# Optimization experiments

Measured on AMD Instinct MI355X. Metric: run time of the kernel, lower is better.

Reference implementation:

```python
import math
import jax, jax.numpy as jnp
from jax import lax

D_MODEL = 1024
BATCH = 32
SEQ = 2048
DEPTH = 2

HEAD_DIM = 64
A_WIDTH = 3 * D_MODEL // 8
HY_WIDTH = D_MODEL // 4
C_WIDTH = D_MODEL - A_WIDTH - HY_WIDTH
MIX_WIDTH = A_WIDTH + HY_WIDTH + C_WIDTH
A_HEADS = A_WIDTH // HEAD_DIM
DILATED_PATTERNS = ((128, 1), (512, 4), (2048, 16))
C_Q_HEADS = C_WIDTH // HEAD_DIM
C_GROUP = 3
C_KV_HEADS = C_Q_HEADS // C_GROUP
C_KV_WIDTH = C_KV_HEADS * HEAD_DIM
Q_BLOCK = 128
GRID_W = 64
ROPE_THETA = 10000.0
HY_ORDER = 2
HY_BANDS = 16
HY_EMB = 1 + 2 * HY_BANDS
HY_HIDDEN = 64
D_FF = 11 * D_MODEL // 4
EPS = 1e-6

A_Q0 = 0
A_K0 = A_Q0 + A_WIDTH
A_V0 = A_K0 + A_WIDTH
HY_0 = A_V0 + A_WIDTH
C_Q0 = HY_0 + (HY_ORDER + 1) * HY_WIDTH
C_K0 = C_Q0 + C_WIDTH
C_V0 = C_K0 + C_KV_WIDTH
PROJ_WIDTH = C_V0 + C_KV_WIDTH


F32 = jnp.float32


def rms_norm(x, g):
    xf = x.astype(F32)
    y = xf * lax.rsqrt(jnp.mean(xf * xf, axis=-1, keepdims=True) + EPS)
    return (y * g.astype(F32)).astype(x.dtype)


def rope_angles(pos, dim):
    freqs = ROPE_THETA ** (-jnp.arange(0, dim, 2, dtype=F32) / dim)
    ang = pos.astype(F32)[:, None] * freqs[None, :]
    return jnp.cos(ang), jnp.sin(ang)


def apply_rope(x, cos, sin):
    xf = x.astype(F32)
    half = x.shape[-1] // 2
    x1, x2 = xf[..., :half], xf[..., half:]
    c, s = cos[None, :, None, :], sin[None, :, None, :]
    return jnp.concatenate([x1 * c - x2 * s, x2 * c + x1 * s], axis=-1).astype(x.dtype)


def axial_rope(x, rows, cols):
    half = x.shape[-1] // 2
    cr, sr = rope_angles(rows, half)
    cc, sc = rope_angles(cols, half)
    return jnp.concatenate([apply_rope(x[..., :half], cr, sr), apply_rope(x[..., half:], cc, sc)], axis=-1)


def dwconv3(x, w, b):
    xp = jnp.pad(x, ((0, 0), (1, 1), (0, 0)))
    return xp[:, :-2] * w[0] + xp[:, 1:-1] * w[1] + xp[:, 2:] * w[2] + b


def dilated_branch(q, k, v, dilation, n_side):
    B, S, H, E = q.shape
    Ls = S // dilation
    blk = n_side
    nb = -(-Ls // blk)
    Lp = nb * blk

    def regroup(a):
        return a.reshape(B, Ls, dilation, H, E).transpose(0, 2, 3, 1, 4)

    qs = jnp.pad(regroup(q), ((0, 0), (0, 0), (0, 0), (0, Lp - Ls), (0, 0))).reshape(B, dilation, H, nb, blk, E)

    def windows(a):
        ap = jnp.pad(regroup(a), ((0, 0), (0, 0), (0, 0), (blk, Lp - Ls + blk), (0, 0)))
        ap = ap.reshape(B, dilation, H, nb + 2, blk, E)
        return jnp.concatenate([ap[:, :, :, :-2], ap[:, :, :, 1:-1], ap[:, :, :, 2:]], axis=4)

    kw, vw = windows(k), windows(v)
    qi = jnp.arange(nb)[:, None, None] * blk + jnp.arange(blk)[None, :, None]
    ki = jnp.arange(nb)[:, None, None] * blk - blk + jnp.arange(3 * blk)[None, None, :]
    valid = (jnp.abs(qi - ki) <= n_side) & (ki >= 0) & (ki < Ls)

    s = jnp.einsum('bdhnqe,bdhnke->bdhnqk', qs, kw).astype(F32) * (E ** -0.5)
    s = jnp.where(valid, s, -1e30)
    m = jnp.max(s, axis=-1, keepdims=True)
    p = jnp.exp(s - m)
    l = jnp.sum(p, axis=-1, keepdims=True)
    o = jnp.einsum('bdhnqk,bdhnke->bdhnqe', (p / l).astype(v.dtype), vw)
    lse = (m + jnp.log(l))[..., 0]

    o = o.reshape(B, dilation, H, Lp, E)[:, :, :, :Ls].transpose(0, 3, 1, 2, 4).reshape(B, S, H, E)
    lse = lse.reshape(B, dilation, H, Lp)[:, :, :, :Ls].transpose(0, 3, 1, 2).reshape(B, S, H)
    return o, lse


def dilated_attention(q, k, v):
    outs, lses = [], []
    for window, dilation in DILATED_PATTERNS:
        o, lse = dilated_branch(q, k, v, dilation, (window // 2) // dilation)
        outs.append(o)
        lses.append(lse)
    w = jax.nn.softmax(jnp.stack(lses, axis=0), axis=0)
    o = jnp.sum(w[..., None] * jnp.stack(outs, axis=0).astype(F32), axis=0)
    return o.astype(q.dtype)


def hyena_filters(L, w1, b1, freq, w2, b2, w3, decay):
    t = jnp.linspace(0.0, 1.0, L, dtype=F32)[:, None]
    bands = jnp.linspace(1e-4, HY_BANDS - 1, HY_BANDS, dtype=F32)
    ang = 2.0 * math.pi * bands[None, :] * jnp.arange(L, dtype=F32)[:, None] / L
    z = jnp.concatenate([t, jnp.cos(ang), -jnp.sin(ang)], axis=-1)
    freq = freq.astype(F32)
    h = jnp.sin(freq[0] * (z @ w1.astype(F32) + b1.astype(F32)))
    h = jnp.sin(freq[1] * (h @ w2.astype(F32) + b2.astype(F32)))
    h = (h @ w3.astype(F32)).reshape(L, HY_ORDER, 2, HY_WIDTH)
    h = h * jnp.exp(-t[:, :, None, None] * decay.astype(F32)[None])
    hf, hb = h[:, :, 0], h[:, :, 1]
    kc = jnp.concatenate([hf, jnp.zeros((1, HY_ORDER, HY_WIDTH), F32), hb[1:][::-1]], axis=0)
    kc = kc / jnp.sum(jnp.abs(kc), axis=0, keepdims=True)
    return jnp.fft.rfft(kc, axis=0)


def fftconv(u, kf, dbias):
    L = u.shape[1]
    uf = u.astype(F32)
    U = jnp.fft.rfft(uf, n=2 * L, axis=1)
    y = jnp.fft.irfft(U * kf[None], n=2 * L, axis=1)[:, :L]
    return (y + uf * dbias.astype(F32)).astype(u.dtype)


def hyena_mixer(p, conv_w, conv_b, w1, b1, freq, w2, b2, w3, decay, dbias):
    S = p.shape[1]
    u = dwconv3(p, conv_w, conv_b)
    v = u[..., :HY_WIDTH]
    x1 = u[..., HY_WIDTH:2 * HY_WIDTH]
    x2 = u[..., 2 * HY_WIDTH:]
    kf = hyena_filters(S, w1, b1, freq, w2, b2, w3, decay)
    z = x1 * fftconv(v, kf[:, 0], dbias[0])
    return x2 * fftconv(z, kf[:, 1], dbias[1])


def axial_gqa(q, k, v, g_q, g_k):
    B, S, _, E = q.shape
    q = rms_norm(q, g_q)
    k = rms_norm(k, g_k)
    ROWS = S // GRID_W
    rows = jnp.repeat(jnp.arange(ROWS), GRID_W)
    cols = jnp.tile(jnp.arange(GRID_W), ROWS)
    q = axial_rope(q, rows, cols)
    k = axial_rope(k, rows, cols)
    nq = S // Q_BLOCK
    qb = q.reshape(B, nq, Q_BLOCK, C_KV_HEADS, C_GROUP, E).transpose(1, 0, 2, 3, 4, 5)
    scale = E ** -0.5

    def attend(qblk):
        s = jnp.einsum('bqgre,bkge->bgrqk', qblk, k).astype(F32) * scale
        pr = jax.nn.softmax(s, axis=-1)
        return jnp.einsum('bgrqk,bkge->bqgre', pr.astype(v.dtype), v)

    o = lax.map(attend, qb)
    return o.transpose(1, 0, 2, 3, 4, 5).reshape(B, S, C_WIDTH)


def conv_geglu(h, w_gate, w_up, conv_w, conv_b, w_down):
    gate = dwconv3(h @ w_gate, conv_w, conv_b)
    return (jax.nn.gelu(gate, approximate=True) * (h @ w_up)) @ w_down


def setup_inputs(seed: int = 0) -> dict:
    key = jax.random.key(seed)
    ks = jax.random.split(key, 32)

    def nrm(k, shape, scale):
        return jax.random.normal(k, shape, F32) * scale

    def gain(k, shape):
        return 1.0 + 0.05 * jax.random.normal(k, shape, F32)

    L_ = DEPTH
    base_decay = jnp.abs(jnp.linspace(math.log(1e-2) / 1.5, math.log(1e-2) / 0.3, HY_WIDTH, dtype=F32))
    hy_decay = base_decay[None, None, None, :] * (1.0 + 0.05 * jax.random.normal(ks[17], (L_, HY_ORDER, 2, HY_WIDTH), F32))
    return {
        "x": jax.random.normal(ks[0], (BATCH, SEQ, D_MODEL), F32),
        "g_mix_pre": gain(ks[1], (L_, D_MODEL)),
        "g_mix_post": gain(ks[2], (L_, D_MODEL)),
        "g_ffn_pre": gain(ks[3], (L_, D_MODEL)),
        "g_ffn_post": gain(ks[4], (L_, D_MODEL)),
        "w_in": nrm(ks[5], (L_, D_MODEL, PROJ_WIDTH), D_MODEL ** -0.5),
        "w_out": nrm(ks[6], (L_, MIX_WIDTH, D_MODEL), MIX_WIDTH ** -0.5),
        "g_q": gain(ks[7], (L_, HEAD_DIM)),
        "g_k": gain(ks[8], (L_, HEAD_DIM)),
        "hy_conv_w": nrm(ks[9], (L_, 3, (HY_ORDER + 1) * HY_WIDTH), 3 ** -0.5),
        "hy_conv_b": nrm(ks[10], (L_, (HY_ORDER + 1) * HY_WIDTH), 0.02),
        "hy_w1": nrm(ks[11], (L_, HY_EMB, HY_HIDDEN), HY_EMB ** -0.5),
        "hy_b1": nrm(ks[12], (L_, HY_HIDDEN), 0.02),
        "hy_freq": gain(ks[13], (L_, 2, HY_HIDDEN)),
        "hy_w2": nrm(ks[14], (L_, HY_HIDDEN, HY_HIDDEN), HY_HIDDEN ** -0.5),
        "hy_b2": nrm(ks[15], (L_, HY_HIDDEN), 0.02),
        "hy_w3": nrm(ks[16], (L_, HY_HIDDEN, HY_ORDER * 2 * HY_WIDTH), HY_HIDDEN ** -0.5),
        "hy_decay": hy_decay,
        "hy_d": nrm(ks[18], (L_, HY_ORDER, HY_WIDTH), 0.1),
        "ffn_w_gate": nrm(ks[19], (L_, D_MODEL, D_FF), D_MODEL ** -0.5),
        "ffn_w_up": nrm(ks[20], (L_, D_MODEL, D_FF), D_MODEL ** -0.5),
        "ffn_conv_w": nrm(ks[21], (L_, 3, D_FF), 3 ** -0.5),
        "ffn_conv_b": nrm(ks[22], (L_, D_FF), 0.02),
        "ffn_w_down": nrm(ks[23], (L_, D_FF, D_MODEL), D_FF ** -0.5),
    }


def reference(x, g_mix_pre, g_mix_post, g_ffn_pre, g_ffn_post, w_in, w_out, g_q, g_k,
              hy_conv_w, hy_conv_b, hy_w1, hy_b1, hy_freq, hy_w2, hy_b2, hy_w3, hy_decay, hy_d,
              ffn_w_gate, ffn_w_up, ffn_conv_w, ffn_conv_b, ffn_w_down):
    B, S, _ = x.shape
    cos1, sin1 = rope_angles(jnp.arange(S), HEAD_DIM)
    for i in range(DEPTH):
        h = rms_norm(x, g_mix_pre[i])
        p = h @ w_in[i]
        qa = apply_rope(p[..., A_Q0:A_K0].reshape(B, S, A_HEADS, HEAD_DIM), cos1, sin1)
        ka = apply_rope(p[..., A_K0:A_V0].reshape(B, S, A_HEADS, HEAD_DIM), cos1, sin1)
        va = p[..., A_V0:HY_0].reshape(B, S, A_HEADS, HEAD_DIM)
        out_a = dilated_attention(qa, ka, va).reshape(B, S, A_WIDTH)
        out_b = hyena_mixer(p[..., HY_0:C_Q0], hy_conv_w[i], hy_conv_b[i], hy_w1[i], hy_b1[i],
                            hy_freq[i], hy_w2[i], hy_b2[i], hy_w3[i], hy_decay[i], hy_d[i])
        qc = p[..., C_Q0:C_K0].reshape(B, S, C_Q_HEADS, HEAD_DIM)
        kc = p[..., C_K0:C_V0].reshape(B, S, C_KV_HEADS, HEAD_DIM)
        vc = p[..., C_V0:PROJ_WIDTH].reshape(B, S, C_KV_HEADS, HEAD_DIM)
        out_c = axial_gqa(qc, kc, vc, g_q[i], g_k[i])
        mix = jnp.concatenate([out_a, out_b, out_c], axis=-1) @ w_out[i]
        x = x + rms_norm(mix, g_mix_post[i])
        h = rms_norm(x, g_ffn_pre[i])
        f = conv_geglu(h, ffn_w_gate[i], ffn_w_up[i], ffn_conv_w[i], ffn_conv_b[i], ffn_w_down[i])
        x = x + rms_norm(f, g_ffn_post[i])
    return x
```

## Files before the change

kernel.hip:

```cpp
#include <hip/hip_runtime.h>
#include <hip/hip_cooperative_groups.h>
#include <cstdio>
namespace cg = cooperative_groups;

#ifndef NPH
#define NPH 15
#endif
#ifndef REPM
#define REPM 0
#endif
#define NREP(bit) ((REPM & (bit)) ? 2 : 1)
#ifndef MK_COOP
#define MK_COOP 1
#endif

#define LAS __attribute__((address_space(3)))
typedef unsigned short bf16_t;
typedef short bf16x8 __attribute__((ext_vector_type(8)));
typedef short bf16x4 __attribute__((ext_vector_type(4)));
typedef float f32x4 __attribute__((ext_vector_type(4)));
typedef float f32x16 __attribute__((ext_vector_type(16)));
typedef unsigned u32x4 __attribute__((ext_vector_type(4)));
typedef unsigned u32x2 __attribute__((ext_vector_type(2)));

// ... 322 lines not shown
                }
            }
        }
    }
};

__device__ __forceinline__ int colmap_in(int R) {
    const int T = R >> 8, rt = R & 255, bj = rt >> 7, wc = (rt >> 5) & 3, n = (rt >> 4) & 1, fq = (rt >> 2) & 3, j = rt & 3;
    const int ch = 4 * T + wc;
    const int l = (ch >= 30 && ch < 38) ? (32 * bj + 16 * n + 4 * fq + j) : (32 * bj + 8 * fq + 4 * n + j);
    return 64 * ch + l;
}
template <int MODE>
__device__ __forceinline__ void transpose_item(const Args& a, int layer, int item, LAS float* scr, int lane) {
    constexpr int K = (MODE == 3) ? FF : DM;
    constexpr int NP = (MODE == 0) ? PW : (MODE == 2 ? 2 * FF : DM);
    constexpr int N = (MODE == 0) ? PW : (MODE == 2 ? FF : DM);
    const int nblk = NP / 32, kb = item / nblk, nb = item % nblk, k0 = 64 * kb, n0 = 32 * nb;
    const int R = n0 + (lane & 31);
    const float* src; int col;
    if (MODE == 0) { src = a.in[5] + (size_t)layer * DM * PW; col = colmap_in(R); }
    else if (MODE == 1) { src = a.in[6] + (size_t)layer * DM * DM; col = (R & ~31) + 8 * ((R >> 2) & 3) + 4 * ((R >> 4) & 1) + (R & 3); }
    else if (MODE == 2) {
        const int T = R >> 8, rt = R & 255, bj = rt >> 7, wc = (rt >> 5) & 3, n = (rt >> 4) & 1, fq = (rt >> 2) & 3, j = rt & 3;
        col = 128 * T + 32 * wc + 8 * fq + 4 * n + j; src = (bj ? a.in[20] : a.in[19]) + (size_t)layer * DM * FF;
    } else { src = a.in[23] + (size_t)layer * FF * DM; col = (R & ~31) + 8 * ((R >> 2) & 3) + 4 * ((R >> 4) & 1) + (R & 3); }
    bf16_t* WT = (bf16_t*)(a.ws + (MODE == 0 ? WS_WIN : MODE == 1 ? WS_WOUT : MODE == 2 ? WS_WGU : WS_WDN)) + (size_t)layer * NP * K;
#pragma unroll 8
    for (int i = 0; i < 32; ++i) { const int kk = 2 * i + (lane >> 5); scr[kk * 33 + (lane & 31)] = src[(size_t)(k0 + kk) * N + col]; }
    asm volatile("s_waitcnt lgkmcnt(0)" ::: "memory");
    const int c = lane & 7;
#pragma unroll
    for (int j = 0; j < 4; ++j) {
        const int n = (lane >> 3) + 8 * j; const LAS float* s = scr + (8 * c) * 33 + n;
        u32x4 o; o.x = pk2(s[0 * 33], s[1 * 33]); o.y = pk2(s[2 * 33], s[3 * 33]); o.z = pk2(s[4 * 33], s[5 * 33]); o.w = pk2(s[6 * 33], s[7 * 33]);
        *(u32x4*)(WT + (size_t)(n0 + n) * K + k0 + 8 * c) = o;
    }
    asm volatile("s_waitcnt lgkmcnt(0)" ::: "memory");
}

__device__ __forceinline__ void norm_row(const float* xrow, const float* g, bf16_t* orow, int lane) {
    f32x4 v[4]; float s = 0.f;
#pragma unroll
    for (int j = 0; j < 4; ++j) { v[j] = *(const f32x4*)(xrow + 4 * lane + 256 * j); s += (v[j][0] * v[j][0] + v[j][1] * v[j][1]) + (v[j][2] * v[j][2] + v[j][3] * v[j][3]); }
    const float rstd = rsqrtf(wave_sum(s) * (1.0f / DM) + EPS);
#pragma unroll
    for (int j = 0; j < 4; ++j) {
        const f32x4 gg = *(const f32x4*)(g + 4 * lane + 256 * j); const f32x4 y = v[j] * rstd * gg;
        u32x2 w; w.x = pk2(y[0], y[1]); w.y = pk2(y[2], y[3]); *(u32x2*)(orow + 4 * lane + 256 * j) = w;
    }
}

__device__ __forceinline__ void hyena_raw(const Args& a, int L, int t, LAS float* scr, int lane) {
    const float tl = (float)t * (1.0f / 2047.0f);
    if (lane < 33) {
        float z;
        if (lane == 0) z = tl;
        else {
            const int k = (lane - 1) & 15;
            const float band = 1e-4f + (float)k * ((15.0f - 1e-4f) / 15.0f);
            const float ang = 2.0f * 3.14159265358979323846f * band * (float)t / 2048.0f;
            z = (lane <= 16) ? cosf(ang) : -sinf(ang);
        }
        scr[lane] = z;
    }
    asm volatile("s_waitcnt lgkmcnt(0)" ::: "memory");
    const float* w1 = a.in[11] + L * 33 * 64; const float* b1 = a.in[12] + L * 64; const float* fr = a.in[13] + L * 128;
    const float* w2 = a.in[14] + L * 64 * 64; const float* b2 = a.in[15] + L * 64; const float* w3 = a.in[16] + (size_t)L * 64 * 1024; const float* dec = a.in[17] + L * 1024;
    float h = b1[lane];
    {
        float wv[33];
#pragma unroll
        for (int j = 0; j < 33; ++j) wv[j] = w1[j * 64 + lane];
#pragma unroll
        for (int j = 0; j < 33; ++j) h += scr[j] * wv[j];
    }
    h = sinf(fr[lane] * h);
    scr[64 + lane] = h;
    asm volatile("s_waitcnt lgkmcnt(0)" ::: "memory");
    float h2 = b2[lane];
#pragma unroll 1
    for (int k0 = 0; k0 < 64; k0 += 32) {
        float wv[32];
#pragma unroll
        for (int k = 0; k < 32; ++k) wv[k] = w2[(k0 + k) * 64 + lane];
#pragma unroll
        for (int k = 0; k < 32; ++k) h2 += scr[64 + k0 + k] * wv[k];
    }
    h2 = sinf(fr[64 + lane] * h2);
    scr[128 + lane] = h2;
    asm volatile("s_waitcnt lgkmcnt(0)" ::: "memory");
    float* raw = (float*)(a.ws + WS_HRAW) + ((size_t)L * 2048 + t) * 1024;
    float o[16];
#pragma unroll
    for (int mth = 0; mth < 16; ++mth) o[mth] = 0.f;
#pragma unroll 1
    for (int k0 = 0; k0 < 64; k0 += 4) {
        float wv[4][16];
#pragma unroll
        for (int k = 0; k < 4; ++k)
#pragma unroll
            for (int mth = 0; mth < 16; ++mth) wv[k][mth] = w3[(k0 + k) * 1024 + lane + 64 * mth];
#pragma unroll
        for (int k = 0; k < 4; ++k) { const float hk = scr[128 + k0 + k];
#pragma unroll
            for (int mth = 0; mth < 16; ++mth) o[mth] += hk * wv[k][mth]; }
    }
#pragma unroll
    for (int mth = 0; mth < 16; ++mth) { const int idx = lane + 64 * mth; raw[idx] = o[mth] * expf(-tl * dec[idx]); }
    asm volatile("s_waitcnt lgkmcnt(0)" ::: "memory");
}

__device__ __forceinline__ void phase0(const Args& a, LAS unsigned char* lds) {
    const int tid = tidx(), wid = tid >> 6, lane = tid & 63;
    const int gw = blockIdx.x * 8 + wid, NGW = gridDim.x * 8;
    LAS float* scr = (LAS float*)(lds + wid * 16384);
    for (int i = blockIdx.x * 512 + tid; i < 2048 * 32 + 64 * 16; i += gridDim.x * 512) {
        if (i < 2048 * 32) {
            const int s = i >> 5, d = i & 31; const double f = pow(10000.0, -(double)d / 32.0), ang = (double)s * f;
            ((float*)(a.ws + WS_RAC))[i] = (float)cos(ang); ((float*)(a.ws + WS_RAS))[i] = (float)sin(ang);
        } else {
            const int k = i - 2048 * 32, p = k >> 4, d = k & 15; const double f = pow(10000.0, -(double)d / 16.0), ang = (double)p * f;
            ((float*)(a.ws + WS_RCC))[k] = (float)cos(ang); ((float*)(a.ws + WS_RCS))[k] = (float)sin(ang);
        }
    }
    constexpr int I0 = 16 * 80, I1 = 16 * 32, I2 = 16 * 176, I3 = 44 * 32, IL = I0 + I1 + I2 + I3;
    for (int it = gw; it < 2 * IL; it += NGW) {
        const int layer = it / IL; int r = it % IL;
        if (r < I0) { transpose_item<0>(a, layer, r, scr, lane); continue; } r -= I0;
        if (r < I1) { transpose_item<1>(a, layer, r, scr, lane); continue; } r -= I1;
        if (r < I2) { transpose_item<2>(a, layer, r, scr, lane); continue; } r -= I2;
        transpose_item<3>(a, layer, r, scr, lane);
    }
    for (int it = gw; it < 2 * 2048; it += NGW) hyena_raw(a, it >> 11, it & 2047, scr, lane);
    for (int r = gw * 32; r < MTOK; r += NGW * 32) {
#pragma unroll 1
        for (int k = 0; k < 32; k += 4) {
            f32x4 v[4][4];
#pragma unroll
            for (int u = 0; u < 4; ++u)
#pragma unroll
                for (int j = 0; j < 4; ++j) v[u][j] = *(const f32x4*)(a.in[0] + (size_t)(r + k + u) * DM + 4 * lane + 256 * j);
#pragma unroll
            for (int u = 0; u < 4; ++u) {
                float s = 0.f;
#pragma unroll
                for (int j = 0; j < 4; ++j) s += (v[u][j][0] * v[u][j][0] + v[u][j][1] * v[u][j][1]) + (v[u][j][2] * v[u][j][2] + v[u][j][3] * v[u][j][3]);
                const float rstd = rsqrtf(wave_sum(s) * (1.0f / DM) + EPS);
                bf16_t* orow = (bf16_t*)(a.ws + WS_H) + (size_t)(r + k + u) * DM;
#pragma unroll
                for (int j = 0; j < 4; ++j) { const f32x4 gg = *(const f32x4*)(a.in[1] + 4 * lane + 256 * j); const f32x4 y = v[u][j] * rstd * gg; u32x2 w; w.x = pk2(y[0], y[1]); w.y = pk2(y[2], y[3]); *(u32x2*)(orow + 4 * lane + 256 * j) = w; }
            }
        }
    }
}

__device__ __forceinline__ void gload32(u32x4 (&r)[4], const unsigned char* ubase, unsigned pitch, int lane) {
#pragma unroll
    for (int i = 0; i < 4; ++i) { const unsigned rr = (unsigned)(lane >> 3) + 8u * i; r[i] = *(const u32x4*)(ubase + rr * pitch + (unsigned)(lane & 7) * 16u); }
}
template <bool SWZ>
__device__ __forceinline__ void lwrite32(LAS unsigned char* dst, const u32x4 (&r)[4], int lane) {
#pragma unroll
    for (int i = 0; i < 4; ++i) { const int rr = (lane >> 3) + 8 * i; const int pc = SWZ ? ((lane & 7) ^ ((rr >> 1) & 7)) : (lane & 7); *(LAS u32x4*)(dst + rr * 128 + pc * 16) = r[i]; }
}
__device__ __forceinline__ void load_kf(LAS const unsigned char* kb, bf16x8 (&kf)[4], int lane) {
    const int kl = lane & 31, h = lane >> 5;
#pragma unroll
    for (int s = 0; s < 4; ++s) { const int pc = (2 * s + h) ^ ((kl >> 1) & 7); kf[s] = *(const LAS bf16x8*)(kb + kl * 128 + pc * 16); }
}
__device__ __forceinline__ void load_vf(LAS const unsigned char* vb, bf16x8 (&vf)[2][2], int lane) {
    const int h = lane >> 5, i16 = lane & 15, q = i16 >> 2, p = i16 & 3, dbase = ((lane >> 4) & 1) * 16;
#pragma unroll
    for (int s2 = 0; s2 < 2; ++s2)
#pragma unroll
        for (int dt = 0; dt < 2; ++dt) {
            const int key = 16 * s2 + 4 * h + q, d0 = 32 * dt + dbase + 4 * p;
            const bf16x4 lo = __builtin_amdgcn_ds_read_tr16_b64_v4i16((LAS bf16x4*)(vb + key * 128 + d0 * 2));
            const bf16x4 hi = __builtin_amdgcn_ds_read_tr16_b64_v4i16((LAS bf16x4*)(vb + (key + 8) * 128 + d0 * 2));
            vf[s2][dt] = (bf16x8){lo[0], lo[1], lo[2], lo[3], hi[0], hi[1], hi[2], hi[3]};
        }
}
template <bool KLDS>
__device__ __forceinline__ void attn_step(const bf16x8 (&kf)[4], LAS const unsigned char* kb, const bf16x8 (&vf)[2][2], const bf16x8 (&qf)[4], f32x16& o0, f32x16& o1, float& m, float& l, int lane, int maskmode) {
    const int ql = lane & 31, h = lane >> 5;
    f32x16 S;
#pragma unroll
    for (int i = 0; i < 16; ++i) S[i] = 0.f;
#pragma unroll
    for (int s = 0; s < 4; ++s) {
        if (KLDS) { const int pc = (2 * s + h) ^ ((ql >> 1) & 7); const bf16x8 k1 = *(const LAS bf16x8*)(kb + ql * 128 + pc * 16); S = __builtin_amdgcn_mfma_f32_32x32x16_bf16(k1, qf[s], S, 0, 0, 0); }
        else S = __builtin_amdgcn_mfma_f32_32x32x16_bf16(kf[s], qf[s], S, 0, 0, 0);
    }
    if (maskmode) {
#pragma unroll
        for (int i = 0; i < 16; ++i) { const int kr = (i & 3) + 8 * (i >> 2) + 4 * h; const bool ok = (maskmode == 1) ? (kr >= ql) : (kr <= ql); S[i] = ok ? S[i] : -1e30f; }
    }
    float tm = S[0];
#pragma unroll
    for (int i = 1; i < 16; ++i) tm = fmaxf(tm, S[i]);
    tm = fmaxf(tm, __shfl_xor(tm, 32));
    const float mn = fmaxf(m, tm), al = fexp2(m - mn); m = mn;
    float ps = 0.f;
#pragma unroll
    for (int i = 0; i < 16; ++i) { S[i] = fexp2(S[i] - mn); ps += S[i]; }
    l = l * al + ps;
#pragma unroll
    for (int i = 0; i < 16; ++i) { o0[i] *= al; o1[i] *= al; }
    bf16x8 pf[2];
#pragma unroll
    for (int s2 = 0; s2 < 2; ++s2) {
        u32x4 w; w.x = pk2n(S[8 * s2 + 0], S[8 * s2 + 1]); w.y = pk2n(S[8 * s2 + 2], S[8 * s2 + 3]); w.z = pk2n(S[8 * s2 + 4], S[8 * s2 + 5]); w.w = pk2n(S[8 * s2 + 6], S[8 * s2 + 7]);
        pf[s2] = __builtin_bit_cast(bf16x8, w);
    }
#pragma unroll
    for (int s2 = 0; s2 < 2; ++s2) {
        o0 = __builtin_amdgcn_mfma_f32_32x32x16_bf16(vf[s2][0], pf[s2], o0, 0, 0, 0);
        o1 = __builtin_amdgcn_mfma_f32_32x32x16_bf16(vf[s2][1], pf[s2], o1, 0, 0, 0);
    }
}

__device__ __forceinline__ void attnA_unit(const Args& a, int unit, LAS unsigned char* lds) {
    const int tid = tidx(), wid = __builtin_amdgcn_readfirstlane(tid >> 6), lane = tid & 63, ql = lane & 31, h = lane >> 5;
    const int b = unit / 24, rem = unit % 24, hh = rem >> 2, blk = rem & 3;
    const bf16_t* P = (const bf16_t*)(a.ws + WS_P);
    bf16_t* OA = (bf16_t*)(a.ws + OFF_OA); float* LSE = (float*)(a.ws + OFF_LSE); bf16_t* MIX = (bf16_t*)(a.ws + WS_MIX);
    LAS unsigned char* wl = lds + wid * 8192;
    const unsigned char* kbase = (const unsigned char*)(P + (size_t)b * SEQ * PW + 384 + 64 * hh);
    const unsigned char* vbase = (const unsigned char*)(P + (size_t)b * SEQ * PW + 768 + 64 * hh);
#pragma unroll 1
    for (int pidx = 0; pidx < 3; ++pidx) {
        const int dl = (pidx == 0) ? 1 : (pidx == 1 ? 4 : 16), Ls = SEQ / dl;
        if (pidx == 2) { __syncthreads(); }
#pragma unroll 1
        for (int e = 0; e < 2; ++e) {
            const int qt = 2 * wid + e, r = qt % dl, i0 = (512 * blk) / dl + 32 * (qt / dl);
            const int tq = dl * (i0 + ql) + r;
            bf16x8 qf[4];
            { const bf16_t* qp = P + ((size_t)b * SEQ + tq) * PW + 64 * hh + 8 * h;
#pragma unroll
              for (int s = 0; s < 4; ++s) qf[s] = *(const bf16x8*)(qp + 16 * s); }
            f32x16 o0, o1;
#pragma unroll
            for (int i = 0; i < 16; ++i) { o0[i] = 0.f; o1[i] = 0.f; }
            float m = -1e30f, l = 0.f;
            int kt0 = 0, kt1 = 4;
            if (i0 - 64 < 0) kt0 = (i0 - 32 < 0) ? 2 : 1;
            if (i0 + 64 >= Ls) kt1 = (i0 + 32 >= Ls) ? 2 : 3;
            const unsigned pitch = (unsigned)dl * (PW * 2);
            u32x4 pk[4], pv[4];
            { const size_t ro = (size_t)(dl * (i0 - 64 + 32 * kt0) + r) * (PW * 2); gload32(pk, kbase + ro, pitch, lane); gload32(pv, vbase + ro, pitch, lane); }
#pragma unroll 1
            for (int kt = kt0; kt <= kt1; ++kt) {
                asm volatile("" ::: "memory");
                lwrite32<true>(wl, pk, lane); lwrite32<false>(wl + 4096, pv, lane);
                if (kt < kt1) { const size_t ro = (size_t)(dl * (i0 - 64 + 32 * (kt + 1)) + r) * (PW * 2); gload32(pk, kbase + ro, pitch, lane); gload32(pv, vbase + ro, pitch, lane); }
                asm volatile("s_waitcnt lgkmcnt(0)" ::: "memory");
                bf16x8 kf[4], vf[2][2];
                load_kf(wl, kf, lane); load_vf(wl + 4096, vf, lane);
                attn_step<false>(kf, wl, vf, qf, o0, o1, m, l, lane, kt == 0 ? 1 : (kt == 4 ? 2 : 0));
                asm volatile("" ::: "memory");
            }
            const float lt = l + __shfl_xor(l, 32);
            const float inv = 1.0f / lt, lse = m + __builtin_amdgcn_logf(lt);
            const size_t tokg = (size_t)b * SEQ + tq;
            if (pidx < 2) {
                bf16_t* op = OA + ((size_t)pidx * MTOK + tokg) * 384 + 64 * hh;
#pragma unroll
                for (int dt = 0; dt < 2; ++dt)
#pragma unroll
                    for (int g = 0; g < 4; ++g) {
                        const f32x16& o = dt ? o1 : o0;
                        u32x2 w; w.x = pk2(o[4 * g] * inv, o[4 * g + 1] * inv); w.y = pk2(o[4 * g + 2] * inv, o[4 * g + 3] * inv);
                        *(u32x2*)(op + 32 * dt + 8 * g + 4 * h) = w;
                    }
                if (h == 0) LSE[((size_t)pidx * MTOK + tokg) * 6 + hh] = lse;
            } else {
                const float l1 = LSE[tokg * 6 + hh], l2 = LSE[((size_t)MTOK + tokg) * 6 + hh];
                const float mx = fmaxf(lse, fmaxf(l1, l2));
                const float w1 = fexp2(l1 - mx), w2 = fexp2(l2 - mx), w3 = fexp2(lse - mx);
                const float wi = 1.0f / (w1 + w2 + w3);
                const float c1 = w1 * wi, c2 = w2 * wi, c3 = w3 * wi * inv;
                const bf16_t* p1 = OA + tokg * 384 + 64 * hh; const bf16_t* p2 = OA + ((size_t)MTOK + tokg) * 384 + 64 * hh;
                bf16_t* op = MIX + tokg * DM + 64 * hh;
#pragma unroll
                for (int dt = 0; dt < 2; ++dt)
#pragma unroll
                    for (int g = 0; g < 4; ++g) {
                        const f32x16& o = dt ? o1 : o0;
                        const int d = 32 * dt + 8 * g + 4 * h;
                        const u32x2 a1 = *(const u32x2*)(p1 + d), a2 = *(const u32x2*)(p2 + d);
                        const float r0 = c1 * bflo(a1.x) + c2 * bflo(a2.x) + c3 * o[4 * g], r1 = c1 * bfhi(a1.x) + c2 * bfhi(a2.x) + c3 * o[4 * g + 1];
                        const float r2 = c1 * bflo(a1.y) + c2 * bflo(a2.y) + c3 * o[4 * g + 2], r3 = c1 * bfhi(a1.y) + c2 * bfhi(a2.y) + c3 * o[4 * g + 3];
                        u32x2 w; w.x = pk2(r0, r1); w.y = pk2(r2, r3);
                        *(u32x2*)(op + d) = w;
                    }
            }
        }
    }
}

__device__ __forceinline__ void attnC_unit(const Args& a, int unit, LAS unsigned char* lds) {
    const int tid = tidx(), wid = __builtin_amdgcn_readfirstlane(tid >> 6), lane = tid & 63, ql = lane & 31, h = lane >> 5;
    const int b = unit / 48, rem = unit % 48, hq = rem >> 3, qb = rem & 7, g = hq / 3;
    const int tq = 256 * qb + 32 * wid + ql;
    const bf16_t* P = (const bf16_t*)(a.ws + WS_P);
    bf16_t* MIX = (bf16_t*)(a.ws + WS_MIX);
    const int srow = tid >> 3, sch = tid & 7;
    const unsigned char* kg = (const unsigned char*)(P + ((size_t)b * SEQ + srow) * PW + CK0 + 64 * g) + sch * 16;
    const unsigned char* vg = (const unsigned char*)(P + ((size_t)b * SEQ + srow) * PW + CV0 + 64 * g) + sch * 16;
    const int kwo = srow * 128 + ((sch ^ ((srow >> 1) & 7)) * 16), vwo = 8192 + srow * 128 + sch * 16;
    const size_t tokg = (size_t)b * SEQ + tq;
    bf16x8 qf[4];
    { const bf16_t* qp = P + tokg * PW + CQ0 + 64 * hq + 8 * h;
#pragma unroll
      for (int s = 0; s < 4; ++s) qf[s] = *(const bf16x8*)(qp + 16 * s); }
    f32x16 o0, o1; float m = -1e30f, l = 0.f;
#pragma unroll
    for (int i = 0; i < 16; ++i) { o0[i] = 0.f; o1[i] = 0.f; }
    constexpr size_t TSTEP = (size_t)64 * PW * 2;
    u32x4 rk = *(const u32x4*)kg, rv = *(const u32x4*)vg;
    __syncthreads();
    *(LAS u32x4*)(lds + kwo) = rk; *(LAS u32x4*)(lds + vwo) = rv;
    rk = *(const u32x4*)(kg + TSTEP); rv = *(const u32x4*)(vg + TSTEP);
    __syncthreads();
#pragma unroll 1
    for (int kt = 0; kt < 32; ++kt) {
        LAS unsigned char* cur = lds + (kt & 1) * 16384;
        LAS unsigned char* nxt = lds + ((kt + 1) & 1) * 16384;
        if (kt + 1 < 32) { *(LAS u32x4*)(nxt + kwo) = rk; *(LAS u32x4*)(nxt + vwo) = rv; }
        if (kt + 2 < 32) { rk = *(const u32x4*)(kg + (size_t)(kt + 2) * TSTEP); rv = *(const u32x4*)(vg + (size_t)(kt + 2) * TSTEP); }
#pragma unroll
        for (int j = 0; j < 2; ++j) {
            bf16x8 kf[4], vf[2][2];
            load_kf(cur + j * 4096, kf, lane); load_vf(cur + 8192 + j * 4096, vf, lane);
            attn_step<false>(kf, cur, vf, qf, o0, o1, m, l, lane, 0);
        }
        __syncthreads();
    }
    const float lt = l + __shfl_xor(l, 32), inv = 1.0f / lt;
    bf16_t* op = MIX + tokg * DM + 640 + 64 * hq;
#pragma unroll
    for (int dt = 0; dt < 2; ++dt)
#pragma unroll
        for (int gg = 0; gg < 4; ++gg) {
            const f32x16& oo = dt ? o1 : o0;
            u32x2 w; w.x = pk2(oo[4 * gg] * inv, oo[4 * gg + 1] * inv); w.y = pk2(oo[4 * gg + 2] * inv, oo[4 * gg + 3] * inv);
            *(u32x2*)(op + 32 * dt + 8 * gg + 4 * h) = w;
        }
}

constexpr int HY_CP = 8192 + 16;
__device__ __forceinline__ void hy_filter(const Args& a, int L, int order, int c, LAS unsigned char* lds) {
    const int tid = tidx();
    LAS float* tmp = (LAS float*)(lds + 66048);
    LAS float* red = (LAS float*)(lds + 66048 + 16384);
    const float* raw = (const float*)(a.ws + WS_HRAW) + (size_t)L * 2048 * 1024 + order * 512 + c;
    float s = 0.f;
    for (int i = tid; i < 4096; i += 512) {
        float v;
        if (i < 2048) v = raw[(size_t)i * 1024];
        else if (i == 2048) v = 0.f;
        else v = raw[(size_t)(4096 - i) * 1024 + 256];
        tmp[i] = v; s += fabsf(v);
    }
    s = wave_sum(s);
    if ((tid & 63) == 0) red[tid >> 6] = s;
    __syncthreads();
    float tot = 0.f;
#pragma unroll
    for (int w = 0; w < 8; ++w) tot += red[w];
    const float inv = 1.0f / tot;
    for (int i = tid; i < 8 * 4096; i += 512) {
        const int q = i >> 12, x = i & 4095;
        const float v = tmp[(q - x) & 4095] * inv;
        *(LAS bf16_t*)(lds + q * HY_CP + x * 2) = (bf16_t)(pk2(v, 0.f) & 0xffffu);
    }
    __syncthreads();
}
template <int EPI>
__device__ __forceinline__ void hy_conv(const Args& a, int L, int c, const bf16_t* U, LAS unsigned char* lds) {
    const int tid = tidx(), wid = tid >> 6, lane = tid & 63, n = lane & 31, h = lane >> 5;
    const bf16_t* UC = (const bf16_t*)(a.ws + OFF_UC);
    bf16_t* Z = (bf16_t*)(a.ws + OFF_Z) + (size_t)c * MTOK;
    bf16_t* MIX = (bf16_t*)(a.ws + WS_MIX);
    const float dbias = a.in[18][L * 512 + EPI * 256 + c];
    const bf16_t* urow = U + (size_t)n * SEQ + 8 * h;
    LAS const unsigned char* fbase = lds + (n & 7) * HY_CP;
    const int foff = 8 * h - (n & ~7);
#pragma unroll 1
    for (int blk = 0; blk < 2; ++blk) {
        const int tb = 8 * wid + 4 * blk;
        f32x16 acc[4];
#pragma unroll
        for (int tt = 0; tt < 4; ++tt)
#pragma unroll
            for (int i = 0; i < 16; ++i) acc[tt][i] = 0.f;
        bf16x8 an[4];
#pragma unroll
        for (int k = 0; k < 4; ++k) an[k] = *(const bf16x8*)(urow + 16 * k);
#pragma unroll 1
        for (int s0 = 0; s0 < SEQ; s0 += 64) {
            bf16x8 ac[4];
#pragma unroll
            for (int k = 0; k < 4; ++k) ac[k] = an[k];
            if (s0 + 64 < SEQ) {
#pragma unroll
                for (int k = 0; k < 4; ++k) an[k] = *(const bf16x8*)(urow + s0 + 64 + 16 * k);
            }
            bf16x8 bfr[10];
            const int D0 = s0 - 32 * tb + foff;
#pragma unroll
            for (int d = 0; d < 10; ++d) { const int x = (D0 + 16 * (d - 6)) & 4095; bfr[d] = *(const LAS bf16x8*)(fbase + x * 2); }
            __builtin_amdgcn_sched_barrier(0);
#pragma unroll
            for (int k = 0; k < 4; ++k)
#pragma unroll
                for (int tt = 0; tt < 4; ++tt) acc[tt] = __builtin_amdgcn_mfma_f32_32x32x16_bf16(ac[k], bfr[k - 2 * tt + 6], acc[tt], 0, 0, 0);
            __builtin_amdgcn_sched_barrier(0);
        }
#pragma unroll
        for (int tt = 0; tt < 4; ++tt)
#pragma unroll
            for (int i = 0; i < 16; ++i) {
                const int bb = (i & 3) + 8 * (i >> 2) + 4 * h, t = 32 * (tb + tt) + n;
                const size_t tok = (size_t)bb * SEQ + t;
                if (EPI == 0) {
                    const float v = bf2f(UC[(size_t)c * MTOK + tok]), x1 = bf2f(UC[((size_t)256 + c) * MTOK + tok]);
                    const float z = x1 * (acc[tt][i] + dbias * v);
                    Z[tok] = (bf16_t)(pk2(z, 0.f) & 0xffffu);
                } else {
                    const float zz = bf2f(Z[tok]), x2 = bf2f(UC[((size_t)512 + c) * MTOK + tok]);
                    const float o = x2 * (acc[tt][i] + dbias * zz);
                    MIX[tok * DM + 384 + c] = (bf16_t)(pk2(o, 0.f) & 0xffffu);
                }
            }
    }
}
__device__ __forceinline__ void hyena_unit(const Args& a, int L, int c, LAS unsigned char* lds) {
    const int tid = tidx();
    const bf16_t* UT = (const bf16_t*)(a.ws + OFF_UT);
    bf16_t* UC = (bf16_t*)(a.ws + OFF_UC);
    const float* cwp = a.in[9] + L * 3 * 768; const float* cbp = a.in[10] + L * 768;
#pragma unroll 1
    for (int k3 = 0; k3 < 3; ++k3) {
        const int hc = 256 * k3 + c;
        const float w0 = cwp[hc], w1 = cwp[768 + hc], w2 = cwp[1536 + hc], bb = cbp[hc];
        const bf16_t* src = UT + (size_t)hc * MTOK; bf16_t* dst = UC + (size_t)hc * MTOK;
        for (int ck = tid; ck < MTOK / 8; ck += 512) {
            const int t0 = ck * 8, s = t0 & 2047;
            const u32x4 v = *(const u32x4*)(src + t0);
            float x[10];
            x[0] = (s == 0) ? 0.f : bf2f(src[t0 - 1]);
            x[1] = bflo(v.x); x[2] = bfhi(v.x); x[3] = bflo(v.y); x[4] = bfhi(v.y); x[5] = bflo(v.z); x[6] = bfhi(v.z); x[7] = bflo(v.w); x[8] = bfhi(v.w);
            x[9] = (s == 2040) ? 0.f : bf2f(src[t0 + 8]);
            float y[8];
#pragma unroll
            for (int j = 0; j < 8; ++j) y[j] = w0 * x[j] + w1 * x[j + 1] + w2 * x[j + 2] + bb;
            u32x4 o; o.x = pk2(y[0], y[1]); o.y = pk2(y[2], y[3]); o.z = pk2(y[4], y[5]); o.w = pk2(y[6], y[7]);
            *(u32x4*)(dst + t0) = o;
        }
    }
    __syncthreads();
    hy_filter(a, L, 0, c, lds);
    hy_conv<0>(a, L, c, UC + (size_t)c * MTOK, lds);
    __syncthreads();
    hy_filter(a, L, 1, c, lds);
    hy_conv<1>(a, L, c, (const bf16_t*)(a.ws + OFF_Z) + (size_t)c * MTOK, lds);
    __syncthreads();
}

__device__ __forceinline__ void row_pass(const bf16_t* F, const float* xold, float* xnew, const float* gpost, const float* gnext, bf16_t* H, int G, int c) {
    const int tid = tidx(), wid = tid >> 6; int lane = tid & 63; asm volatile("" : "+v"(lane));
    f32x4 gp[4], gn[4];
#pragma unroll
    for (int j = 0; j < 4; ++j) { gp[j] = *(const f32x4*)(gpost + 4 * lane + 256 * j); gn[j] = gnext ? *(const f32x4*)(gnext + 4 * lane + 256 * j) : (f32x4){0.f, 0.f, 0.f, 0.f}; }
    for (int rb = (c * 8 + wid) * 32; rb < MTOK; rb += G * 8 * 32) {
#pragma unroll 1
        for (int k = 0; k < 32; k += 4) {
            u32x2 fw[4][4]; f32x4 x[4][4];
#pragma unroll
            for (int u = 0; u < 4; ++u) {
                const size_t ro = (size_t)(rb + k + u) * DM + 4 * lane;
#pragma unroll
                for (int j = 0; j < 4; ++j) { fw[u][j] = *(const u32x2*)(F + ro + 256 * j); x[u][j] = *(const f32x4*)(xold + ro + 256 * j); }
            }
#pragma unroll
            for (int u = 0; u < 4; ++u) {
                const size_t ro = (size_t)(rb + k + u) * DM + 4 * lane;
                f32x4 f[4]; float s = 0.f;
#pragma unroll
                for (int j = 0; j < 4; ++j) { f[j] = (f32x4){bflo(fw[u][j].x), bfhi(fw[u][j].x), bflo(fw[u][j].y), bfhi(fw[u][j].y)}; s += (f[j][0] * f[j][0] + f[j][1] * f[j][1]) + (f[j][2] * f[j][2] + f[j][3] * f[j][3]); }
                const float rstd = rsqrtf(wave_sum(s) * (1.0f / DM) + EPS);
                float s2 = 0.f;
#pragma unroll
                for (int j = 0; j < 4; ++j) { x[u][j] = x[u][j] + f[j] * rstd * gp[j]; *(f32x4*)(xnew + ro + 256 * j) = x[u][j]; s2 += (x[u][j][0] * x[u][j][0] + x[u][j][1] * x[u][j][1]) + (x[u][j][2] * x[u][j][2] + x[u][j][3] * x[u][j][3]); }
                if (gnext) {
                    const float rstd2 = rsqrtf(wave_sum(s2) * (1.0f / DM) + EPS);
#pragma unroll
                    for (int j = 0; j < 4; ++j) { const f32x4 y = x[u][j] * rstd2 * gn[j]; u32x2 w; w.x = pk2(y[0], y[1]); w.y = pk2(y[2], y[3]); *(u32x2*)(H + ro + 256 * j) = w; }
                }
            }
        }
    }
}

__device__ __forceinline__ void ffn_fixup(const Args& a, int L, int panel) {
    const float* EP = (const float*)(a.ws + OFF_EP); const float* EG = (const float*)(a.ws + OFF_EG); const float* EU = (const float*)(a.ws + OFF_EU);
    bf16_t* ACT = (bf16_t*)(a.ws + WS_P);
    const float* cw = a.in[21] + (size_t)L * 3 * FF;
    int tid0 = tidx(); asm volatile("" : "+v"(tid0));
    for (int i = tid0; i < 8 * FF; i += 512) {
        const int e = i / FF, c = i % FF, gi = 4 * panel + (e >> 1), side = e & 1;
        const int row = 64 * gi + (side ? 63 : 0);
        const size_t eo = ((size_t)gi * 2 + side) * FF + c;
        float nb = 0.f, w;
        if (side == 0) { w = cw[c]; if ((row & 2047) != 0) nb = EG[((size_t)(gi - 1) * 2 + 1) * FF + c]; }
        else { w = cw[2 * FF + c]; if ((row & 2047) != 2047) nb = EG[((size_t)(gi + 1) * 2) * FF + c]; }
        const float pre = EP[eo] + w * nb;
        const float act = gelu_tanh(pre) * EU[eo];
        ACT[(size_t)row * FF + c] = (bf16_t)(pk2(act, 0.f) & 0xffffu);
    }
}

__device__ __forceinline__ void run_phase(const Args& a0, int ph, LAS unsigned char* lds) {
    Args a = a0;
#pragma unroll
    for (int i = 0; i < 24; ++i) { const __attribute__((address_space(1))) float* p = (const __attribute__((address_space(1))) float*)a0.in[i]; asm volatile("" : "+s"(p)); a.in[i] = (const float*)p; }
    { __attribute__((address_space(1))) float* p = (__attribute__((address_space(1))) float*)a0.out; asm volatile("" : "+s"(p)); a.out = (float*)p; }
    { __attribute__((address_space(1))) unsigned char* p = (__attribute__((address_space(1))) unsigned char*)a0.ws; asm volatile("" : "+s"(p)); a.ws = (unsigned char*)p; }
    int G = gridDim.x, c = blockIdx.x; asm volatile("" : "+s"(G), "+s"(c));
#ifndef PHM
#define PHM 63
#endif
    if (ph == 0) { for (int rep = 0; rep < NREP(32); ++rep) { phase0(a, lds); __syncthreads(); } return; }
    const int L = (ph - 1) / 7, sub = (ph - 1) % 7;
    bf16_t* H = (bf16_t*)(a.ws + WS_H);
    bf16_t* Fb = (bf16_t*)(a.ws + WS_F);
    if (sub == 0) {
        pg8::Gemm g{H, (const bf16_t*)(a.ws + WS_WIN) + (size_t)L * PW * DM, MTOK, PW, DM};
        pg8::StaticOrder S; S.init(MTOK, PW, G, c);
        EpiIn E{(bf16_t*)(a.ws + WS_P), (bf16_t*)(a.ws + OFF_UT), (const float*)(a.ws + WS_RAC), (const float*)(a.ws + WS_RAS), (const float*)(a.ws + WS_RCC), (const float*)(a.ws + WS_RCS),
                a.in[7] + L * 64, a.in[8] + L * 64, lds + 131072};
        for (int rep = 0; rep < NREP(8); ++rep) pg8::gemm_phase(lds, g, S, E);
    } else if (sub == 1) {
        for (int rep = 0; rep < NREP(1); ++rep) for (int ch = c; ch < 256; ch += G) hyena_unit(a, L, ch, lds);
        for (int rep = 0; rep < NREP(2); ++rep) for (int u = c; u < 1536; u += G) attnC_unit(a, u, lds);
        for (int rep = 0; rep < NREP(4); ++rep) { __syncthreads(); for (int u = c; u < 768; u += G) { attnA_unit(a, u, lds); __syncthreads(); } }
    } else if (sub == 2) {
        pg8::Gemm g{(const bf16_t*)(a.ws + WS_MIX), (const bf16_t*)(a.ws + WS_WOUT) + (size_t)L * DM * DM, MTOK, DM, DM};
        pg8::StaticOrder S; S.init(MTOK, DM, G, c); EpiF E{Fb};
        for (int rep = 0; rep < NREP(64); ++rep) pg8::gemm_phase(lds, g, S, E);
    } else if (sub == 3) {
        row_pass(Fb, L == 0 ? a.in[0] : a.out, a.out, a.in[2] + L * DM, a.in[3] + L * DM, H, G, c);
    } else if (sub == 4) {
        pg8::Gemm g{H, (const bf16_t*)(a.ws + WS_WGU) + (size_t)L * 2 * FF * DM, MTOK, 2 * FF, DM};
        pg8::StaticOrder S; S.init(MTOK, 2 * FF, G, c);
        EpiGU E{(bf16_t*)(a.ws + WS_P), (float*)(a.ws + OFF_EP), (float*)(a.ws + OFF_EG), (float*)(a.ws + OFF_EU), a.in[21] + (size_t)L * 3 * FF, a.in[22] + (size_t)L * FF};
        for (int rep = 0; rep < NREP(16); ++rep) pg8::gemm_phase(lds, g, S, E);
    } else if (sub == 5) {
        pg8::Gemm g{(const bf16_t*)(a.ws + WS_P), (const bf16_t*)(a.ws + WS_WDN) + (size_t)L * DM * FF, MTOK, DM, FF};
        pg8::StaticOrder S; S.init(MTOK, DM, G, c); EpiF E{Fb};
        { Unit u; int last = -1; for (int i = 0; S.next(i, u); ++i) if (u.pm != last) { ffn_fixup(a, L, u.pm); last = u.pm; } }
        __syncthreads();
        pg8::gemm_phase(lds, g, S, E);
    } else {
        row_pass(Fb, a.out, a.out, a.in[4] + L * DM, L == 0 ? a.in[1] + DM : nullptr, H, G, c);
    }
}

#define XB_TMO      128
#define XB_XCNT(j)  (256  + 64 * (j))
#define XB_XSUB(j)  (1280 + 64 * (j))
#define XB_XGEN(j)  (2304 + 64 * (j))
#define XB_TOP      3328
#define XB_TOPGEN   3392
#define XB_SPIN_CAP (1u << 22)
__device__ __forceinline__ unsigned xb_ld(unsigned* p)              { return __hip_atomic_load(p, __ATOMIC_RELAXED, __HIP_MEMORY_SCOPE_AGENT); }
__device__ __forceinline__ unsigned xb_add(unsigned* p, unsigned v) { return __hip_atomic_fetch_add(p, v, __ATOMIC_RELAXED, __HIP_MEMORY_SCOPE_AGENT); }
__device__ __forceinline__ unsigned xb_xcc_id() { return (unsigned)__builtin_amdgcn_s_getreg((3 << 11) | 20) & 0xFu; }
#define XB_SPIN(cond, bar) do { unsigned _sp = 0; while (cond) { __builtin_amdgcn_s_sleep(1); \
    if ((++_sp & 255u) == 0u) { if (xb_ld(&(bar)[XB_TMO])) break; if (_sp > XB_SPIN_CAP) { atomicAdd(&(bar)[XB_TMO], 1u); break; } } } } while (0)
struct XbCensus { unsigned nloc, nx; };
__device__ __forceinline__ XbCensus xcd_barrier_complete(unsigned* bar, unsigned x) {
    const unsigned G = gridDim.x;
    unsigned sum, cnt, mine, sp = 0u;
    for (;;) {
        sum = 0u; cnt = 0u; mine = 0u;
#pragma unroll
        for (unsigned j = 0; j < 16; ++j) { const unsigned c = xb_ld(&bar[XB_XCNT(j)]); sum += c; cnt += (c > 0u) ? 1u : 0u; mine = (j == x) ? c : mine; }
        if (sum == G) break;
        __builtin_amdgcn_s_sleep(1);
        if ((++sp & 255u) == 0u) { if (xb_ld(&bar[XB_TMO])) break; if (sp > XB_SPIN_CAP) { atomicAdd(&bar[XB_TMO], 1u); break; } }
    }
    XbCensus r; r.nloc = mine > 0u ? mine : 1u; r.nx = cnt > 0u ? cnt : 1u; return r;
}
__device__ __forceinline__ void xcd_barrier(unsigned* bar, unsigned x, bool first) {
    asm volatile("s_waitcnt vmcnt(0)" ::: "memory");
    __syncthreads();
    if (threadIdx.x == 0) {
        __builtin_amdgcn_s_waitcnt(0);
        unsigned* slot = bar + 4096 + 2 * blockIdx.x;
        XbCensus cs;
        if (first) { cs = xcd_barrier_complete(bar, x); slot[0] = cs.nloc; slot[1] = cs.nx; }
        else { cs.nloc = xb_ld(slot); cs.nx = xb_ld(slot + 1); }
        const unsigned nloc = cs.nloc, nx = cs.nx;
        const unsigned old = xb_add(&bar[XB_XSUB(x)], 1u);
        const unsigned gen = old / nloc;
        if (old + 1u == (gen + 1u) * nloc) {
            __builtin_amdgcn_fence(__ATOMIC_RELEASE, "agent");
            asm volatile("s_waitcnt vmcnt(0)" ::: "memory");
            const unsigned og = xb_add(&bar[XB_TOP], 1u);
            const unsigned tg = og / nx;
            if (og + 1u == (tg + 1u) * nx) xb_add(&bar[XB_TOPGEN], 1u);
            else XB_SPIN(xb_ld(&bar[XB_TOPGEN]) == tg, bar);
            __builtin_amdgcn_fence(__ATOMIC_ACQUIRE, "agent");
            xb_add(&bar[XB_XGEN(x)], 1u);
            asm volatile("s_waitcnt vmcnt(0)" ::: "memory");
        } else {
            XB_SPIN(xb_ld(&bar[XB_XGEN(x)]) == gen, bar);
            __builtin_amdgcn_fence(__ATOMIC_ACQUIRE, "agent");
            asm volatile("s_waitcnt vmcnt(0)" ::: "memory");
        }
    }
    __syncthreads();
}

__global__ __launch_bounds__(512, 2) void mk_fwd(Args a) {
    extern __shared__ __attribute__((aligned(16))) unsigned char lds_raw[];
    LAS unsigned char* lds = (LAS unsigned char*)lds_raw;
    unsigned* bar = (unsigned*)a.ws;
    unsigned xcc = 0u;
    if (a.coop) { xcc = xb_xcc_id(); if (threadIdx.x == 0) (void)xb_add(&bar[XB_XCNT(xcc)], 1u); }
    (void)xcc;
    for (int ph = a.ph_lo; ph < a.ph_hi; ++ph) {
        run_phase(a, ph, lds);
        if (a.coop && ph + 1 < a.ph_hi) {
            if (ph == 0) cg::this_grid().sync();
            else xcd_barrier(bar, xb_xcc_id(), ph == 1);
        }
    }
}

extern "C" void kernel_launch(void* const* d_in, const int* in_sizes, int n_in, void* d_out, int out_size, void* d_ws, size_t ws_size, hipStream_t stream) {
    static int grid = 0;
    if (grid == 0) {
        if (n_in != 24 || out_size != MTOK * DM || ws_size < WS_END) { fprintf(stderr, "kernel_launch: unexpected shapes / workspace (n_in %d out %d ws %zu need %zu)\n", n_in, out_size, ws_size, (size_t)WS_END); grid = -1; return; }
        int dev = 0, cus = 0, per_cu = 0;
        hipGetDevice(&dev); hipDeviceGetAttribute(&cus, hipDeviceAttributeMultiprocessorCount, dev);
        if (hipFuncSetAttribute((const void*)mk_fwd, hipFuncAttributeMaxDynamicSharedMemorySize, LDS_BYTES) != hipSuccess) { fprintf(stderr, "kernel_launch: hipFuncSetAttribute failed\n"); grid = -1; return; }
        if (hipOccupancyMaxActiveBlocksPerMultiprocessor(&per_cu, (const void*)mk_fwd, 512, LDS_BYTES) != hipSuccess || per_cu < 1) { fprintf(stderr, "kernel_launch: occupancy query says %d\n", per_cu); per_cu = 1; }
        (void)hipGetLastError();
        grid = cus;
    }
    if (grid < 0) return;
    if (hipMemsetAsync(d_ws, 0, 32768, stream) != hipSuccess) { fprintf(stderr, "kernel_launch: memset of the barrier words failed\n"); return; }
    Args a{};
    for (int i = 0; i < 24; ++i) a.in[i] = (const float*)d_in[i];
    a.out = (float*)d_out; a.ws = (unsigned char*)d_ws;
#if MK_COOP
    a.ph_lo = 0; a.ph_hi = NPH; a.coop = 1;
    void* args[] = {&a};
    hipError_t e = hipLaunchCooperativeKernel((const void*)mk_fwd, dim3(grid), dim3(512), args, LDS_BYTES, stream);
    if (e != hipSuccess) fprintf(stderr, "cooperative launch failed: %s (grid %d)\n", hipGetErrorString(e), grid);
#else
    for (int ph = 0; ph < NPH; ++ph) {
        a.ph_lo = ph; a.ph_hi = ph + 1; a.coop = 0;
        hipLaunchKernelGGL(mk_fwd, dim3(grid), dim3(512), LDS_BYTES, stream, a);
    }
#endif
}
```

Measured before the change: 6.356 ms.

## Process two query tiles per wave in GQA attention to reuse K/V tiles

Each attention-C work unit now covers 512 query rows instead of 256, with each wave holding two 32-row query fragments and running the attention step for both against the same K/V tile loaded into LDS. The number of units is halved, so K/V global loads and LDS staging per query are halved. Separately, the sched_barrier fences around the Hyena MFMA loop are removed, letting the compiler interleave LDS loads with MFMAs. The change doubles accumulator register use per wave, which risks lower occupancy or spills, and leaves fewer units for load balancing across blocks.

```diff
diff --git a/kernel.hip b/kernel.hip
--- a/kernel.hip
+++ b/kernel.hip
@@ -648,22 +648,24 @@
 
 __device__ __forceinline__ void attnC_unit(const Args& a, int unit, LAS unsigned char* lds) {
     const int tid = tidx(), wid = __builtin_amdgcn_readfirstlane(tid >> 6), lane = tid & 63, ql = lane & 31, h = lane >> 5;
-    const int b = unit / 48, rem = unit % 48, hq = rem >> 3, qb = rem & 7, g = hq / 3;
-    const int tq = 256 * qb + 32 * wid + ql;
+    const int b = unit / 24, rem = unit % 24, hq = rem >> 2, qb = rem & 3, g = hq / 3;
     const bf16_t* P = (const bf16_t*)(a.ws + WS_P);
     bf16_t* MIX = (bf16_t*)(a.ws + WS_MIX);
     const int srow = tid >> 3, sch = tid & 7;
     const unsigned char* kg = (const unsigned char*)(P + ((size_t)b * SEQ + srow) * PW + CK0 + 64 * g) + sch * 16;
     const unsigned char* vg = (const unsigned char*)(P + ((size_t)b * SEQ + srow) * PW + CV0 + 64 * g) + sch * 16;
     const int kwo = srow * 128 + ((sch ^ ((srow >> 1) & 7)) * 16), vwo = 8192 + srow * 128 + sch * 16;
-    const size_t tokg = (size_t)b * SEQ + tq;
-    bf16x8 qf[4];
-    { const bf16_t* qp = P + tokg * PW + CQ0 + 64 * hq + 8 * h;
-#pragma unroll
-      for (int s = 0; s < 4; ++s) qf[s] = *(const bf16x8*)(qp + 16 * s); }
-    f32x16 o0, o1; float m = -1e30f, l = 0.f;
-#pragma unroll
-    for (int i = 0; i < 16; ++i) { o0[i] = 0.f; o1[i] = 0.f; }
+    const size_t tok0 = (size_t)b * SEQ + 512 * qb + 64 * wid + ql;
+    bf16x8 qf[2][4]; f32x16 o0[2], o1[2]; float m[2], l[2];
+#pragma unroll
+    for (int e = 0; e < 2; ++e) {
+        const bf16_t* qp = P + (tok0 + 32 * e) * PW + CQ0 + 64 * hq + 8 * h;
+#pragma unroll
+        for (int s = 0; s < 4; ++s) qf[e][s] = *(const bf16x8*)(qp + 16 * s);
+#pragma unroll
+        for (int i = 0; i < 16; ++i) { o0[e][i] = 0.f; o1[e][i] = 0.f; }
+        m[e] = -1e30f; l[e] = 0.f;
+    }
     constexpr size_t TSTEP = (size_t)64 * PW * 2;
     u32x4 rk = *(const u32x4*)kg, rv = *(const u32x4*)vg;
     __syncthreads();
@@ -680,20 +682,24 @@
         for (int j = 0; j < 2; ++j) {
             bf16x8 kf[4], vf[2][2];
             load_kf(cur + j * 4096, kf, lane); load_vf(cur + 8192 + j * 4096, vf, lane);
-            attn_step<false>(kf, cur, vf, qf, o0, o1, m, l, lane, 0);
+#pragma unroll
+            for (int e = 0; e < 2; ++e) attn_step<false>(kf, cur, vf, qf[e], o0[e], o1[e], m[e], l[e], lane, 0);
         }
         __syncthreads();
     }
-    const float lt = l + __shfl_xor(l, 32), inv = 1.0f / lt;
-    bf16_t* op = MIX + tokg * DM + 640 + 64 * hq;
-#pragma unroll
-    for (int dt = 0; dt < 2; ++dt)
-#pragma unroll
-        for (int gg = 0; gg < 4; ++gg) {
-            const f32x16& oo = dt ? o1 : o0;
-            u32x2 w; w.x = pk2(oo[4 * gg] * inv, oo[4 * gg + 1] * inv); w.y = pk2(oo[4 * gg + 2] * inv, oo[4 * gg + 3] * inv);
-            *(u32x2*)(op + 32 * dt + 8 * gg + 4 * h) = w;
-        }
+#pragma unroll
+    for (int e = 0; e < 2; ++e) {
+        const float lt = l[e] + __shfl_xor(l[e], 32), inv = 1.0f / lt;
+        bf16_t* op = MIX + (tok0 + 32 * e) * DM + 640 + 64 * hq;
+#pragma unroll
+        for (int dt = 0; dt < 2; ++dt)
+#pragma unroll
+            for (int gg = 0; gg < 4; ++gg) {
+                const f32x16& oo = dt ? o1[e] : o0[e];
+                u32x2 w; w.x = pk2(oo[4 * gg] * inv, oo[4 * gg + 1] * inv); w.y = pk2(oo[4 * gg + 2] * inv, oo[4 * gg + 3] * inv);
+                *(u32x2*)(op + 32 * dt + 8 * gg + 4 * h) = w;
+            }
+    }
 }
 
 constexpr int HY_CP = 8192 + 16;
@@ -758,12 +764,10 @@
             const int D0 = s0 - 32 * tb + foff;
 #pragma unroll
             for (int d = 0; d < 10; ++d) { const int x = (D0 + 16 * (d - 6)) & 4095; bfr[d] = *(const LAS bf16x8*)(fbase + x * 2); }
-            __builtin_amdgcn_sched_barrier(0);
 #pragma unroll
             for (int k = 0; k < 4; ++k)
 #pragma unroll
                 for (int tt = 0; tt < 4; ++tt) acc[tt] = __builtin_amdgcn_mfma_f32_32x32x16_bf16(ac[k], bfr[k - 2 * tt + 6], acc[tt], 0, 0, 0);
-            __builtin_amdgcn_sched_barrier(0);
         }
 #pragma unroll
         for (int tt = 0; tt < 4; ++tt)
@@ -891,7 +895,7 @@
         for (int rep = 0; rep < NREP(8); ++rep) pg8::gemm_phase(lds, g, S, E);
     } else if (sub == 1) {
         for (int rep = 0; rep < NREP(1); ++rep) for (int ch = c; ch < 256; ch += G) hyena_unit(a, L, ch, lds);
-        for (int rep = 0; rep < NREP(2); ++rep) for (int u = c; u < 1536; u += G) attnC_unit(a, u, lds);
+        for (int rep = 0; rep < NREP(2); ++rep) for (int u = c; u < 768; u += G) attnC_unit(a, u, lds);
         for (int rep = 0; rep < NREP(4); ++rep) { __syncthreads(); for (int u = c; u < 768; u += G) { attnA_unit(a, u, lds); __syncthreads(); } }
     } else if (sub == 2) {
         pg8::Gemm g{(const bf16_t*)(a.ws + WS_MIX), (const bf16_t*)(a.ws + WS_WOUT) + (size_t)L * DM * DM, MTOK, DM, DM};
```

Result: faster. 6.215 ms (-2.2%).
